# Kernel tuning notes

Hardware: AMD Instinct MI355X
Metric: run time of the kernel (lower is better)

Reference implementation:

```python
"""Two layers of a conditioned hybrid decoder trunk (post-norm with DeepNorm residual scaling).

Inputs:  x (BATCH, SEQ, D_MODEL) residual stream, c (BATCH, D_MODEL) per-sequence
conditioning vector, plus per-layer parameters stacked on a leading DEPTH axis.
Output:  (BATCH, SEQ, D_MODEL).

Each layer = [hybrid token-mixing sub-layer] then [squared-ReLU MLP sub-layer], each as
  x <- LayerNorm(ALPHA * x + gate(c) * sublayer(x * (1 + scale(c)) + shift(c))).
The token-mixing sub-layer runs three causal mixers in parallel off ONE combined input
projection: RWKV-7 time mixing (8 heads x 64), a Conformer convolution module (512 ch,
width-31 causal depthwise conv) and a multi-scale causal pooling mixer (4 groups x 128,
windows 2/4/8/16). Each branch is projected to D_MODEL, the three are merged by
per-channel sigmoid gates computed from the same input, then one output projection.
"""
import jax
import jax.numpy as jnp
from jax import lax

D_MODEL = 1024
BATCH = 8
SEQ = 8192
DEPTH = 2

RW_HEADS = 8
RW_HEAD = 64
RW = RW_HEADS * RW_HEAD
RW_LORA_W = 64
RW_LORA_A = 64
RW_LORA_G = 128
RW_LORA_V = 32
RW_GN_EPS = 64e-5
CV = 512
CONV_WIDTH = 31
POOL_WINDOWS = (2, 4, 8, 16)
N_POOL = len(POOL_WINDOWS)
PW = 512
PG = PW // N_POOL
N_BRANCH = 3
D_FF = 4 * D_MODEL
N_ADA = 6
LN_EPS = 1e-5
ALPHA = (2 * DEPTH) ** 0.25
BETA = (8 * DEPTH) ** -0.25

RW_SHIFT = 3 * RW + RW_LORA_W + RW_LORA_A + RW_LORA_G
CV_OFF = RW_SHIFT
PL_OFF = CV_OFF + 2 * CV
GT_OFF = PL_OFF + PW
C_MAIN = GT_OFF + N_BRANCH * D_MODEL


def _layernorm(x, g, b, eps=LN_EPS):
    xf = x.astype(jnp.float32)
    mu = xf.mean(-1, keepdims=True)
    var = jnp.square(xf - mu).mean(-1, keepdims=True)
    y = (xf - mu) * lax.rsqrt(var + eps)
    return (y * g.astype(jnp.float32) + b.astype(jnp.float32)).astype(x.dtype)


def _token_shift(z, mu):
    """RWKV token shift on projected columns: z_t + mu * (z_{t-1} - z_t), z_{-1} = 0."""
    prev = jnp.pad(z[:, :-1], ((0, 0), (1, 0), (0, 0)))
    return z + (prev - z) * mu


def _rwkv7_recurrence(r, w, k, v, a, b):
    """All inputs (B,S,H,N) float32. State S (B,H,N_v,N_k):
    S_t = S_{t-1} diag(w_t) + (S_{t-1} a_t) b_t^T + v_t k_t^T ;  y_t = S_t r_t."""
    Bn, S, H, N = r.shape

    def step(state, inp):
        r_t, w_t, k_t, v_t, a_t, b_t = inp
        sa = jnp.einsum('bhvk,bhk->bhv', state, a_t)
        state = (state * w_t[:, :, None, :] + sa[..., None] * b_t[:, :, None, :]
                 + v_t[..., None] * k_t[:, :, None, :])
        y_t = jnp.einsum('bhvk,bhk->bhv', state, r_t)
        return state, y_t

    s0 = jnp.zeros((Bn, H, N, N), jnp.float32)
    xs = tuple(jnp.moveaxis(t, 1, 0) for t in (r, w, k, v, a, b))
    _, y = lax.scan(step, s0, xs)
    return jnp.moveaxis(y, 0, 1)


def _rwkv7_branch(z, lv, v_first, w0, w2, a0, a2, g2, v0, v2, k_k, k_a, r_k, gn_g, gn_b, w_o):
    """z: token-shifted RWKV columns (B,S,RW_SHIFT); lv: value-residual LoRA input or None."""
    Bn, S, _ = z.shape
    f32 = jnp.float32
    r, k, v, lw, la, lg = jnp.split(
        z, [RW, 2 * RW, 3 * RW, 3 * RW + RW_LORA_W, 3 * RW + RW_LORA_W + RW_LORA_A], axis=-1)
    w_log = -jax.nn.softplus(-(w0 + jnp.tanh(lw) @ w2).astype(f32)) - 0.5
    decay = jnp.exp(-jnp.exp(w_log))
    a = jax.nn.sigmoid(a0 + la @ a2)
    g = jax.nn.sigmoid(lg) @ g2
    if v_first is None:
        v_first = v
    else:
        v = v + (v_first - v) * jax.nn.sigmoid(v0 + lv @ v2)

    def heads(t):
        return t.astype(f32).reshape(Bn, S, RW_HEADS, RW_HEAD)

    kk = heads(k * k_k)
    kk = kk / jnp.maximum(jnp.sqrt(jnp.sum(kk * kk, -1, keepdims=True)), 1e-12)
    a_h = heads(a)
    k_h = heads(k * (1 + (a - 1) * k_a))
    r_h = heads(r)
    v_h = heads(v)
    y = _rwkv7_recurrence(r_h, decay.reshape(Bn, S, RW_HEADS, RW_HEAD), k_h, v_h, -kk, kk * a_h)
    mu = y.mean(-1, keepdims=True)
    var = jnp.square(y - mu).mean(-1, keepdims=True)
    y = (y - mu) * lax.rsqrt(var + RW_GN_EPS)
    y = y.reshape(Bn, S, RW) * gn_g.astype(f32) + gn_b.astype(f32)
    bonus = jnp.sum(r_h * k_h * r_k.astype(f32), -1, keepdims=True) * v_h
    y = (y + bonus.reshape(Bn, S, RW)).astype(z.dtype) * g
    return y @ w_o, v_first


def _conv_branch(u, conv_w, conv_b, ln_g, ln_b, w_o):
    """Conformer convolution module: GLU -> causal depthwise conv -> LN -> swish -> pointwise."""
    val, gate = jnp.split(u, 2, axis=-1)
    h = val * jax.nn.sigmoid(gate)
    h = lax.conv_general_dilated(
        h, conv_w[:, None, :], window_strides=(1,),
        padding=((CONV_WIDTH - 1, 0),),
        dimension_numbers=('NWC', 'WIO', 'NWC'),
        feature_group_count=CV) + conv_b
    h = jax.nn.silu(_layernorm(h, ln_g, ln_b))
    return h @ w_o


def _pool_branch(p, lin_w, scale, w_o):
    """Causal multi-scale pooling: per group, trailing-window mean minus token, group linear map."""
    Bn, S, _ = p.shape
    pf = p.astype(jnp.float32)
    cs = jnp.cumsum(pf, axis=1)
    t1 = jnp.arange(1, S + 1, dtype=jnp.float32)[None, :, None]
    outs = []
    for gi, win in enumerate(POOL_WINDOWS):
        sl = slice(gi * PG, (gi + 1) * PG)
        csg = cs[..., sl]
        lower = jnp.pad(csg[:, :S - win], ((0, 0), (win, 0), (0, 0)))
        mean = (csg - lower) / jnp.minimum(t1, float(win))
        outs.append(mean - pf[..., sl])
    pooled = jnp.stack(outs, axis=2).astype(p.dtype)
    mixed = jnp.einsum('bsgc,gcd->bsgd', pooled, lin_w).reshape(Bn, S, PW)
    return (mixed * scale) @ w_o


def setup_inputs(seed: int = 0) -> dict:
    key = jax.random.key(seed)
    ks = iter(jax.random.split(key, 40))
    f32 = jnp.float32

    def nrm(shape, s):
        return jax.random.normal(next(ks), shape, f32) * s

    def unif(shape, lo, hi):
        return jax.random.uniform(next(ks), shape, f32, lo, hi)

    L, D, Lv = DEPTH, D_MODEL, DEPTH - 1
    return {
        "x": nrm((BATCH, SEQ, D), 1.0),
        "c": nrm((BATCH, D), 1.0),
        "ada_w": nrm((L, D, N_ADA * D), 0.5 * D ** -0.5),
        "ada_b": nrm((L, N_ADA * D), 0.02),
        "w_in": nrm((L, D, C_MAIN), D ** -0.5),
        "w_in_vres": nrm((Lv, D, RW_LORA_V), D ** -0.5),
        "shift_mu": unif((L, RW_SHIFT), 0.0, 1.0),
        "shift_mu_vres": unif((Lv, RW_LORA_V), 0.0, 1.0),
        "rw_w0": unif((L, RW), -5.0, -1.0),
        "rw_w2": nrm((L, RW_LORA_W, RW), 0.5 * RW_LORA_W ** -0.5),
        "rw_a0": nrm((L, RW), 0.1),
        "rw_a2": nrm((L, RW_LORA_A, RW), 0.5 * RW_LORA_A ** -0.5),
        "rw_g2": nrm((L, RW_LORA_G, RW), RW_LORA_G ** -0.5),
        "rw_v0": 1.0 + nrm((Lv, RW), 0.1),
        "rw_v2": nrm((Lv, RW_LORA_V, RW), 0.5 * RW_LORA_V ** -0.5),
        "rw_kk": 0.85 + nrm((L, RW), 0.05),
        "rw_ka": 1.0 + nrm((L, RW), 0.05),
        "rw_rk": nrm((L, RW_HEADS, RW_HEAD), 0.1),
        "rw_gn_g": 1.0 + nrm((L, RW), 0.05),
        "rw_gn_b": nrm((L, RW), 0.02),
        "rw_wo": nrm((L, RW, D), BETA * RW ** -0.5),
        "cv_w": nrm((L, CONV_WIDTH, CV), CONV_WIDTH ** -0.5),
        "cv_b": nrm((L, CV), 0.02),
        "cv_ln_g": 1.0 + nrm((L, CV), 0.05),
        "cv_ln_b": nrm((L, CV), 0.02),
        "cv_wo": nrm((L, CV, D), BETA * CV ** -0.5),
        "pl_w": nrm((L, N_POOL, PG, PG), PG ** -0.5),
        "pl_scale": 1.0 + nrm((L, PW), 0.1),
        "pl_wo": nrm((L, PW, D), BETA * PW ** -0.5),
        "w_out": nrm((L, D, D), BETA * D ** -0.5),
        "ln_m_g": 1.0 + nrm((L, D), 0.05),
        "ln_m_b": nrm((L, D), 0.02),
        "mlp_w1": nrm((L, D, D_FF), BETA * D ** -0.5),
        "mlp_w2": nrm((L, D_FF, D), BETA * D_FF ** -0.5),
        "ln_f_g": 1.0 + nrm((L, D), 0.05),
        "ln_f_b": nrm((L, D), 0.02),
    }


def reference(x, c, ada_w, ada_b, w_in, w_in_vres, shift_mu, shift_mu_vres,
              rw_w0, rw_w2, rw_a0, rw_a2, rw_g2, rw_v0, rw_v2, rw_kk, rw_ka, rw_rk,
              rw_gn_g, rw_gn_b, rw_wo, cv_w, cv_b, cv_ln_g, cv_ln_b, cv_wo,
              pl_w, pl_scale, pl_wo, w_out, ln_m_g, ln_m_b, mlp_w1, mlp_w2,
              ln_f_g, ln_f_b):
    Bn, S, D = x.shape
    cond = jax.nn.silu(c)
    v_first = None
    for l in range(DEPTH):
        ada = (cond @ ada_w[l] + ada_b[l])[:, None, :]
        sh_m, sc_m, gt_m, sh_f, sc_f, gt_f = jnp.split(ada, N_ADA, axis=-1)

        h = x * (1 + sc_m) + sh_m
        if l == 0:
            proj = h @ w_in[l]
            lv = None
        else:
            proj = h @ jnp.concatenate([w_in[l], w_in_vres[l - 1]], axis=1)
            lv = _token_shift(proj[..., C_MAIN:], shift_mu_vres[l - 1])
        z = _token_shift(proj[..., :RW_SHIFT], shift_mu[l])
        u = proj[..., CV_OFF:PL_OFF]
        p = proj[..., PL_OFF:GT_OFF]
        gates = jax.nn.sigmoid(proj[..., GT_OFF:C_MAIN]).reshape(Bn, S, N_BRANCH, D)

        y_rw, v_first = _rwkv7_branch(
            z, lv, v_first, rw_w0[l], rw_w2[l], rw_a0[l], rw_a2[l], rw_g2[l],
            rw_v0[l - 1] if l > 0 else None, rw_v2[l - 1] if l > 0 else None,
            rw_kk[l], rw_ka[l], rw_rk[l], rw_gn_g[l], rw_gn_b[l], rw_wo[l])
        y_cv = _conv_branch(u, cv_w[l], cv_b[l], cv_ln_g[l], cv_ln_b[l], cv_wo[l])
        y_pl = _pool_branch(p, pl_w[l], pl_scale[l], pl_wo[l])
        merged = gates[:, :, 0] * y_rw + gates[:, :, 1] * y_cv + gates[:, :, 2] * y_pl
        x = _layernorm(ALPHA * x + gt_m * (merged @ w_out[l]), ln_m_g[l], ln_m_b[l])

        h = x * (1 + sc_f) + sh_f
        y_ff = jnp.square(jax.nn.relu(h @ mlp_w1[l])) @ mlp_w2[l]
        x = _layernorm(ALPHA * x + gt_f * y_ff, ln_f_g[l], ln_f_b[l])
    return x
```

## Files before the change

kernel.hip:

```cpp
#include <hip/hip_runtime.h>
#include <hip/hip_cooperative_groups.h>
#include <cstdio>
#include <cstdint>
namespace cg = cooperative_groups;
__device__ __forceinline__ int opq_tid() { int t = threadIdx.x; asm volatile("" : "+v"(t)); return t; }
__device__ __forceinline__ int opq_bid() { int t = blockIdx.x; asm volatile("" : "+s"(t)); return t; }
__device__ __forceinline__ int opq_gdim() { int t = gridDim.x; asm volatile("" : "+s"(t)); return t; }
#ifndef DUPM
#define DUPM 0
#endif
#ifndef PHM
#define PHM 0x7fff
#endif
namespace pg8 {
#define PG8_LAS __attribute__((address_space(3)))
typedef unsigned short bf16_t;
typedef short bf16x8 __attribute__((ext_vector_type(8)));
typedef float f32x4 __attribute__((ext_vector_type(4)));
typedef unsigned u32x4 __attribute__((ext_vector_type(4)));
constexpr int BM = 256, BK = 64, HALF = 128, HTB = HALF * BK * 2  , STAGE_BYTES = 8 * HTB, NXCD = 8, WGM = 8;

__host__ __device__ __forceinline__ int lds_byte(int r, int c) { const int st = (r >> 4) * 2 + (c >> 5), rr = r & 15, cc = c & 31, ob = rr * 64 + cc * 2; return st * 1024 + (ob ^ (((ob >> 9) & 1) << 5)); }
__host__ __device__ __forceinline__ void stage_rc(int b, int& R, int& C) { const int st = b / 1024, sb = b % 1024, swz = sb ^ (((sb >> 9) & 1) << 5); R = (st >> 1) * 16 + swz / 64; C = (st & 1) * 32 + (swz % 64) / 2; }
__host__ __device__ __forceinline__ int perm32(int rho) { const int n = rho >> 4, i = rho & 15; return 8 * (i >> 2) + 4 * n + (i & 3); }
// ... 79 lines not shown
            if constexpr (SP2) {
            PG8_LDB(B0, 0, 0); PG8_LDB(B1, 0, 1); PG8_SCHED; PG8_LDA(At, 0, 0); PG8_STAGE(PG8_SA(1, 1), a1 + hstep, voffA);
            PG8_WAIT_V(8); PG8_WAIT_L(0); PG8_BAR; PG8_MMA(0, 0, At, B0); PG8_MMA(0, 1, At, B1); PG8_BAR; PG8_SCHED;
            PG8_LDA(At, 0, 1); PG8_STAGE(PG8_SB(0, 0), b2, voffB); PG8_STAGE(PG8_SB(0, 1), b2 + hstep, voffB); PG8_STAGE(PG8_SA(0, 0), a2, voffA);
            PG8_WAIT_V(8); PG8_WAIT_L(0); PG8_BAR; PG8_MMA(1, 0, At, B0); PG8_MMA(1, 1, At, B1); PG8_BAR; PG8_SCHED;
            PG8_LDB(B0, 1, 0); PG8_LDB(B1, 1, 1); PG8_SCHED; PG8_LDA(At, 1, 0); PG8_STAGE(PG8_SA(0, 1), a2 + hstep, voffA);
            PG8_WAIT_V(8); PG8_WAIT_L(0); PG8_BAR; PG8_MMA(0, 0, At, B0); PG8_MMA(0, 1, At, B1); PG8_BAR; PG8_SCHED;
            PG8_LDA(At, 1, 1); PG8_STAGE(PG8_SB(1, 0), b3, voffB); PG8_STAGE(PG8_SB(1, 1), b3 + hstep, voffB); PG8_STAGE(PG8_SA(1, 0), a3, voffA);
            PG8_WAIT_V(8); PG8_WAIT_L(0); PG8_BAR; PG8_MMA(1, 0, At, B0); PG8_MMA(1, 1, At, B1); PG8_BAR; PG8_SCHED;
            } else {
            PG8_LDB(B0, 0, 0); PG8_SCHED; PG8_LDA(At, 0, 0); PG8_STAGE(PG8_SA(1, 1), a1 + hstep, voffA);
            PG8_WAIT_L(8); PG8_BAR; PG8_WAIT_L(0); PG8_MMA(0, 0, At, B0); PG8_BAR; PG8_SCHED;
            PG8_LDB(B1, 0, 1); PG8_STAGE(PG8_SB(0, 0), b2, voffB);
            PG8_BAR; PG8_WAIT_L(0); PG8_MMA(0, 1, At, B1); PG8_BAR;
            PG8_LDA(At, 0, 1); PG8_STAGE(PG8_SA(0, 0), a2, voffA);
            PG8_BAR; PG8_WAIT_L(0); PG8_MMA(1, 0, At, B0); PG8_BAR; PG8_SCHED;
            PG8_STAGE(PG8_SB(0, 1), b2 + hstep, voffB);
            PG8_WAIT_V(6); PG8_BAR; PG8_MMA(1, 1, At, B1); PG8_BAR;
            PG8_LDB(B0, 1, 0); PG8_SCHED; PG8_LDA(At, 1, 0); PG8_STAGE(PG8_SA(0, 1), a2 + hstep, voffA);
            PG8_WAIT_L(8); PG8_BAR; PG8_WAIT_L(0); PG8_MMA(0, 0, At, B0); PG8_BAR; PG8_SCHED;
            PG8_LDB(B1, 1, 1); PG8_STAGE(PG8_SB(1, 0), b3, voffB);
            PG8_BAR; PG8_WAIT_L(0); PG8_MMA(0, 1, At, B1); PG8_BAR;
            PG8_LDA(At, 1, 1); PG8_STAGE(PG8_SA(1, 0), a3, voffA);
            PG8_BAR; PG8_WAIT_L(0); PG8_MMA(1, 0, At, B0); PG8_BAR; PG8_SCHED;
            PG8_STAGE(PG8_SB(1, 1), b3 + hstep, voffB);
            PG8_WAIT_V(6); PG8_BAR; PG8_MMA(1, 1, At, B1); PG8_BAR;
            }
        }
        if constexpr (ALIGN_EPI) { if (wr == 0) PG8_BAR; }
        if constexpr (!Epi::AFTER_DRAIN) { E(acc, cur, wr, wc, fr, fq); S.done(cur); }
        if (!has_next) break;
#pragma unroll
        for (int a = 0; a < 2; ++a)
#pragma unroll
            for (int b = 0; b < 2; ++b)
#pragma unroll
                for (int m = 0; m < 4; ++m)
#pragma unroll
                    for (int n = 0; n < 2; ++n) acc[a][b][m][n] = (f32x4){0.f, 0.f, 0.f, 0.f};
        cur = nxt; cA = nA; cB = nB; ++ui;
        if constexpr (ALIGN_EPI) { if (wr == 1) PG8_BAR; }
    }
    PG8_WAIT_V(0);
    if constexpr (!ALIGN_EPI) { if (wr == 0) PG8_BAR; }
    PG8_BAR;
    if constexpr (Epi::AFTER_DRAIN) { E.fused(acc, cur, wr, wc, fr, fq, lds, wid, lane); S.done(cur); }
#undef PG8_SA
#undef PG8_SB
#undef PG8_STAGE
#undef PG8_LDA
#undef PG8_LDB
#undef PG8_MMA
#undef PG8_WAIT_V
#undef PG8_WAIT_L
#undef PG8_BAR
#undef PG8_SCHED
}
}

#define LAS __attribute__((address_space(3)))
typedef unsigned short bf16;
typedef pg8::f32x4 f32x4;
typedef pg8::u32x4 u32x4;
typedef unsigned u32x2 __attribute__((ext_vector_type(2)));
using pg8::Unit;

constexpr int M = 65536, D = 1024, SEQ = 8192;
constexpr float ALPHA = 1.4142135623730951f;
constexpr float LN_EPS = 1e-5f, GN_EPS = 64e-5f;
constexpr int LDS_BYTES = 147456;

constexpr size_t MiB = (size_t)1 << 20;
constexpr size_t WS_ADAP = 1 * MiB, WS_ADA = 4 * MiB, WS_WLORA0 = 5 * MiB, WS_WLORA1 = 6 * MiB, WS_WINA0 = 8 * MiB, WS_WINA1 = 15 * MiB,
    WS_WG0 = 22 * MiB, WS_WG1 = 28 * MiB, WS_WBR0 = 34 * MiB, WS_WBR1 = 37 * MiB, WS_WOUT0 = 40 * MiB, WS_WOUT1 = 42 * MiB,
    WS_W1_0 = 44 * MiB, WS_W1_1 = 52 * MiB, WS_W2_0 = 60 * MiB, WS_W2_1 = 68 * MiB, WS_VFIRST = 76 * MiB, WS_H = 140 * MiB, WS_AR = 268 * MiB;
constexpr size_t AR_ZR = 0, AR_CG = 224 * MiB, AR_PL = 288 * MiB, AR_LV = 352 * MiB, AR_LO = 224 * MiB, AR_YCV = 480 * MiB, AR_POOL = 544 * MiB,
    AR_YRW = 608 * MiB, AR_LA = 672 * MiB, AR_P = 0, AR_HID = 0;
constexpr size_t WS_END = WS_AR + 720 * MiB;

struct Args { const float* in[36]; float* out; unsigned char* ws; };
typedef const Args __attribute__((address_space(4)))* ArgsP;
__device__ __forceinline__ ArgsP launder(ArgsP p) { asm volatile("" : "+s"(p)); return p; }

#define LDS_WAIT() asm volatile("s_waitcnt lgkmcnt(0)" ::: "memory")
__device__ __forceinline__ unsigned f2bf(float f) { unsigned u = __builtin_bit_cast(unsigned, f); return (u + 0x7fffu + ((u >> 16) & 1u)) >> 16; }
__device__ __forceinline__ unsigned pk2(float lo, float hi) { return pg8::cvt_pk_bf16(lo, hi); }
__device__ __forceinline__ float bflo(unsigned u) { return __uint_as_float(u << 16); }
__device__ __forceinline__ float bfhi(unsigned u) { return __uint_as_float(u & 0xffff0000u); }
__device__ __forceinline__ float bf1(unsigned short u) { return __uint_as_float(((unsigned)u) << 16); }
__device__ __forceinline__ float sigm(float x) { return 1.f / (1.f + __expf(-x)); }
__device__ __forceinline__ void unpack8(const u32x4 v, float (&o)[8]) { o[0] = bflo(v.x); o[1] = bfhi(v.x); o[2] = bflo(v.y); o[3] = bfhi(v.y); o[4] = bflo(v.z); o[5] = bfhi(v.z); o[6] = bflo(v.w); o[7] = bfhi(v.w); }
__device__ __forceinline__ u32x4 pack8(const float (&o)[8]) { u32x4 r; r.x = pk2(o[0], o[1]); r.y = pk2(o[2], o[3]); r.z = pk2(o[4], o[5]); r.w = pk2(o[6], o[7]); return r; }
__device__ __forceinline__ void load8f(const float* p, float (&o)[8]) { const f32x4 a = *(const f32x4*)p, b = *(const f32x4*)(p + 4); o[0] = a.x; o[1] = a.y; o[2] = a.z; o[3] = a.w; o[4] = b.x; o[5] = b.y; o[6] = b.z; o[7] = b.w; }
__device__ __forceinline__ float wave_sum(float v) {
#pragma unroll
    for (int o = 1; o < 64; o <<= 1) v += __shfl_xor(v, o);
    return v;
}
template <int CTRL> __device__ __forceinline__ float dppf(float x) { return __builtin_bit_cast(float, __builtin_amdgcn_update_dpp(0, __builtin_bit_cast(int, x), CTRL, 0xF, 0xF, true)); }
__device__ __forceinline__ float red4(float x) { x += dppf<0xB1>(x); x += dppf<0x4E>(x); return x; }
__device__ __forceinline__ float red8(float x) { x = red4(x); x += dppf<0x141>(x); return x; }
__device__ __forceinline__ float red16(float x) { x = red8(x); x += dppf<0x140>(x); return x; }

__device__ __forceinline__ void store8(bf16* p, const f32x4 v0, const f32x4 v1) {
    u32x4 w; w.x = pk2(v0[0], v0[1]); w.y = pk2(v0[2], v0[3]); w.z = pk2(v1[0], v1[1]); w.w = pk2(v1[2], v1[3]); *(u32x4*)p = w;
}
struct EpiG1 {
    static constexpr bool PERM = true, AFTER_DRAIN = false;
    bf16 *ZR, *CG, *PL, *LV;
    __device__ __forceinline__ void operator()(const f32x4 (&acc)[2][2][4][2], const Unit& u, int wr, int wc, int fr, int fq) const {
        const int row0 = u.pm * 256 + wr * 64 + fr, pn = u.pn, cin = wc * 32 + 8 * fq;
        if (pn < 7 || (pn >= 11 && pn < 13)) {
            bf16* base = pn < 7 ? ZR : PL; const int ldc = pn < 7 ? 1792 : 512, col0 = (pn < 7 ? pn : pn - 11) * 256 + cin;
#pragma unroll
            for (int ai = 0; ai < 2; ++ai)
#pragma unroll
                for (int m = 0; m < 4; ++m) { bf16* rp = base + (size_t)(row0 + ai * 128 + m * 16) * ldc + col0;
#pragma unroll
                    for (int bj = 0; bj < 2; ++bj) store8(rp + bj * 128, acc[ai][bj][m][0], acc[ai][bj][m][1]); }
        } else if (pn < 11) {
            const int col0 = (pn - 7) * 128 + cin;
#pragma unroll
            for (int ai = 0; ai < 2; ++ai)
#pragma unroll
                for (int m = 0; m < 4; ++m) { f32x4 h0, h1;
#pragma unroll
                    for (int i = 0; i < 4; ++i) { h0[i] = acc[ai][0][m][0][i] * sigm(acc[ai][1][m][0][i]); h1[i] = acc[ai][0][m][1][i] * sigm(acc[ai][1][m][1][i]); }
                    store8(CG + (size_t)(row0 + ai * 128 + m * 16) * 512 + col0, h0, h1); }
        } else {
            if (wc == 0) {
#pragma unroll
                for (int ai = 0; ai < 2; ++ai)
#pragma unroll
                    for (int m = 0; m < 4; ++m) store8(LV + (size_t)(row0 + ai * 128 + m * 16) * 32 + 8 * fq, acc[ai][0][m][0], acc[ai][0][m][1]);
            }
        }
    }
};
struct EpiLora {
    static constexpr bool PERM = true, AFTER_DRAIN = false;
    bf16* O; int ldc; const float *w0, *a0, *v0;
    __device__ __forceinline__ void operator()(const f32x4 (&acc)[2][2][4][2], const Unit& u, int wr, int wc, int fr, int fq) const {
        const int row0 = u.pm * 256 + wr * 64 + fr, type = u.pn >> 1, cin = wc * 32 + 8 * fq;
#pragma unroll
        for (int bj = 0; bj < 2; ++bj) {
            const int cb = u.pn * 256 + bj * 128 + cin, pc = cb & 511;
            f32x4 p0 = (f32x4){0.f, 0.f, 0.f, 0.f}, p1 = p0;
            if (type == 0) { p0 = *(const f32x4*)(w0 + pc); p1 = *(const f32x4*)(w0 + pc + 4); }
            else if (type == 1) { p0 = *(const f32x4*)(a0 + pc); p1 = *(const f32x4*)(a0 + pc + 4); }
            else if (type == 3) { p0 = *(const f32x4*)(v0 + pc); p1 = *(const f32x4*)(v0 + pc + 4); }
#pragma unroll
            for (int ai = 0; ai < 2; ++ai)
#pragma unroll
                for (int m = 0; m < 4; ++m) { f32x4 v0_ = acc[ai][bj][m][0] + p0, v1_ = acc[ai][bj][m][1] + p1;
                    if (type != 2) {
                        const float sc = type == 0 ? 0.60653065971f : 1.f;
#pragma unroll
                        for (int i = 0; i < 4; ++i) { v0_[i] = sc * sigm(v0_[i]); v1_[i] = sc * sigm(v1_[i]); } }
                    store8(O + (size_t)(row0 + ai * 128 + m * 16) * ldc + cb, v0_, v1_); }
        }
    }
};
template <int MODE  > struct EpiBf {
    static constexpr bool PERM = true, AFTER_DRAIN = false;
    bf16* O; int ldc;
    __device__ __forceinline__ void operator()(const f32x4 (&acc)[2][2][4][2], const Unit& u, int wr, int wc, int fr, int fq) const {
// ... 313 lines not shown
            f32x2 s0 = {0.f, 0.f}, s1 = {0.f, 0.f}; const int row = 4 * wave + (lane >> 4), seg = lane & 15;
            __syncthreads();
            for (int c = 0; c < 256; c += 2) { sc_scan(s0, s1, 0, row, seg, lane, lds); __syncthreads(); sc_scan(s0, s1, 1, row, seg, lane, lds); __syncthreads(); }
        } else {
            const int hl = tid - 256, cg = hl & 15, ch = h * 64 + 4 * cg, vc = h * 64 + 16 * rg + cg;
            const f32x4 mur = *(const f32x4*)(a->in[6] + l * 1792 + ch), muk = *(const f32x4*)(a->in[6] + l * 1792 + 512 + ch);
            const f32x4 kkc = *(const f32x4*)(a->in[15] + l * 512 + ch), kac = *(const f32x4*)(a->in[16] + l * 512 + ch);
            const float muv = a->in[6][l * 1792 + 1024 + vc];
            HSet SA, SB;
            sc_load(SA, 0, l, b, h, rg, hl, ZR, LO, ldlo, VF); sc_prep(SA, 0, 0, l, b, h, rg, hl, lds, VF, mur, muk, kkc, kac, muv);
            sc_load(SA, 1, l, b, h, rg, hl, ZR, LO, ldlo, VF); sc_load(SB, 2, l, b, h, rg, hl, ZR, LO, ldlo, VF);
            __syncthreads();
            for (int c = 0; c < 256; c += 2) {
                if (c > 0) sc_yred(c - 1, 1, b, h, rg, hl, lds, YRW);
                sc_prep(SA, c + 1, 1, l, b, h, rg, hl, lds, VF, mur, muk, kkc, kac, muv);
                if (DUPM & 32) { f32x4 m2 = mur; asm volatile("" : "+v"(m2) :: "memory"); sc_prep(SA, c + 1, 1, l, b, h, rg, hl, lds, VF, m2, muk, kkc, kac, muv); }
                sc_load(SA, c + 3, l, b, h, rg, hl, ZR, LO, ldlo, VF);
                __syncthreads();
                sc_yred(c, 0, b, h, rg, hl, lds, YRW);
                sc_prep(SB, c + 2, 0, l, b, h, rg, hl, lds, VF, mur, muk, kkc, kac, muv);
                if (DUPM & 32) { f32x4 m2 = mur; asm volatile("" : "+v"(m2) :: "memory"); sc_prep(SB, c + 2, 0, l, b, h, rg, hl, lds, VF, m2, muk, kkc, kac, muv); }
                sc_load(SB, c + 4, l, b, h, rg, hl, ZR, LO, ldlo, VF);
                __syncthreads();
            }
            sc_yred(255, 1, b, h, rg, hl, lds, YRW);
        }
        __syncthreads();
    }
}
__device__ __forceinline__ void post_phase(ArgsP a_, int l) {
    const ArgsP a = launder(a_);
    const int tid = opq_tid(), lane = tid & 63, wave = tid >> 6, gw = opq_bid() * 8 + wave, NGW = opq_gdim() * 8, c8 = 8 * lane;
    unsigned char* ar = a->ws + WS_AR;
    const bf16* ZR = (const bf16*)(ar + AR_ZR); const bf16* LO = (const bf16*)(ar + AR_LO); const int ldlo = l ? 2048 : 1536;
    const bf16* VF = (const bf16*)(a->ws + WS_VFIRST); bf16* YRW = (bf16*)(ar + AR_YRW);
    float mur[8], muk[8], muv[8], ka[8], rk[8], gng[8], gnb[8];
    load8f(a->in[6] + l * 1792 + c8, mur); load8f(a->in[6] + l * 1792 + 512 + c8, muk); load8f(a->in[6] + l * 1792 + 1024 + c8, muv);
    load8f(a->in[16] + l * 512 + c8, ka); load8f(a->in[17] + l * 512 + c8, rk); load8f(a->in[18] + l * 512 + c8, gng); load8f(a->in[19] + l * 512 + c8, gnb);
    for (int rb = gw; rb < 2048; rb += NGW)
        for (int rr = 0; rr < 32; ++rr) {
            const size_t m = (size_t)rb * 32 + rr; const int s = (int)(m & 8191);
            const bf16* zr = ZR + m * 1792 + c8; const bf16* lo = LO + m * ldlo + c8;
            float y[8], rt[8], kt[8], vt[8], rp[8], kp[8], vp[8], av[8], g[8];
            unpack8(*(const u32x4*)(YRW + m * 512 + c8), y);
            unpack8(*(const u32x4*)zr, rt); unpack8(*(const u32x4*)(zr + 512), kt); unpack8(*(const u32x4*)(zr + 1024), vt);
            if (s > 0) { unpack8(*(const u32x4*)(zr - 1792), rp); unpack8(*(const u32x4*)(zr - 1792 + 512), kp); unpack8(*(const u32x4*)(zr - 1792 + 1024), vp); }
            else {
#pragma unroll
                for (int i = 0; i < 8; ++i) { rp[i] = 0.f; kp[i] = 0.f; vp[i] = 0.f; } }
            unpack8(*(const u32x4*)(lo + 512), av); unpack8(*(const u32x4*)(lo + 1024), g);
            float bon = 0.f, sy = 0.f;
#pragma unroll
            for (int i = 0; i < 8; ++i) { const float r = rt[i] + (rp[i] - rt[i]) * mur[i], k = kt[i] + (kp[i] - kt[i]) * muk[i]; vt[i] = vt[i] + (vp[i] - vt[i]) * muv[i];
                bon += r * (k * (1.f + (av[i] - 1.f) * ka[i])) * rk[i]; sy += y[i]; }
            if (l) { float vm[8], vf[8]; unpack8(*(const u32x4*)(lo + 1536), vm); unpack8(*(const u32x4*)(VF + m * 512 + c8), vf);
#pragma unroll
                for (int i = 0; i < 8; ++i) vt[i] = vt[i] + (vf[i] - vt[i]) * vm[i]; }
            bon = red8(bon); const float mean = red8(sy) * (1.f / 64.f); float q = 0.f;
#pragma unroll
            for (int i = 0; i < 8; ++i) { y[i] -= mean; q += y[i] * y[i]; }
            const float rstd = 1.0f / sqrtf(red8(q) * (1.f / 64.f) + GN_EPS);
#pragma unroll
            for (int i = 0; i < 8; ++i) y[i] = (y[i] * rstd * gng[i] + gnb[i] + bon * vt[i]) * g[i];
            *(u32x4*)(YRW + m * 512 + c8) = pack8(y);
        }
}
__device__ __forceinline__ void combine_phase(ArgsP a_) {
    const ArgsP a = launder(a_);
    const int gt = opq_bid() * 512 + opq_tid(), NT = opq_gdim() * 512;
    const bf16* P = (const bf16*)(a->ws + WS_AR + AR_P); bf16* Hm = (bf16*)(a->ws + WS_H);
    for (int i = gt; i < M * 128; i += NT) { const size_t m = (size_t)(i >> 7); const int c8 = (i & 127) * 8; float p0[8], p1[8], p2[8];
        unpack8(*(const u32x4*)(P + m * 3072 + c8), p0); unpack8(*(const u32x4*)(P + m * 3072 + 1024 + c8), p1); unpack8(*(const u32x4*)(P + m * 3072 + 2048 + c8), p2);
#pragma unroll
        for (int q = 0; q < 8; ++q) p0[q] = (p0[q] + p1[q]) + p2[q];
        *(u32x4*)(Hm + m * 1024 + c8) = pack8(p0); }
}

#ifndef DUPM
#define DUPM 0
#endif
#ifndef PHM
#define PHM 0x7fff
#endif
__global__ void __launch_bounds__(512, 2) fwd_kernel(Args kargs) {
    extern __shared__ __attribute__((aligned(16))) unsigned char lds_raw[];
    LAS unsigned char* lds = (LAS unsigned char*)lds_raw;
    cg::grid_group grid = cg::this_grid();
    const ArgsP ak = (ArgsP)__builtin_amdgcn_kernarg_segment_ptr();

    if (PHM & 1) p0_phase(ak, lds); grid.sync();
    if (PHM & 2) p0b_phase(ak); grid.sync();
#pragma unroll 1
    for (int l = 0; l < 2; ++l) {
        if (PHM & 4) { const ArgsP a = launder(ak); const int G = opq_gdim(), bx = opq_bid(); unsigned char* ws = a->ws; unsigned char* ar = ws + WS_AR; bf16* H = (bf16*)(ws + WS_H); const float* adal = (const float*)(ws + WS_ADA) + l * 49152; (void)ar; (void)H; (void)adal;
          pg8::Gemm g{H, nullptr, nullptr, 0, (const bf16*)(ws + (l ? WS_WINA1 : WS_WINA0)), M, l ? 3584 : 3328, 1024};
          pg8::StaticOrder S; S.init(M, g.N, G, bx);
          EpiG1 E{(bf16*)(ar + AR_ZR), (bf16*)(ar + AR_CG), (bf16*)(ar + AR_PL), (bf16*)(ar + AR_LV)};
          pg8::gemm_phase<EpiG1, pg8::StaticOrder, true, true>(lds, g, S, E); }
        grid.sync();
        if (PHM & 8) prep_phase(ak, l, lds); grid.sync();
        if (DUPM & 1) { prep_phase(ak, l, lds); grid.sync(); }
        if (PHM & 16) { const ArgsP a = launder(ak); const int G = opq_gdim(), bx = opq_bid(); unsigned char* ws = a->ws; unsigned char* ar = ws + WS_AR; bf16* H = (bf16*)(ws + WS_H); const float* adal = (const float*)(ws + WS_ADA) + l * 49152; (void)ar; (void)H; (void)adal;
          pg8::Gemm g{(const bf16*)(ar + AR_LA), nullptr, nullptr, 0, (const bf16*)(ws + (l ? WS_WLORA1 : WS_WLORA0)), M, l ? 2048 : 1536, l ? 384 : 256};
          pg8::StaticOrder S; S.init(M, g.N, G, bx);
          EpiLora E{(bf16*)(ar + AR_LO), l ? 2048 : 1536, a->in[8] + l * 512, a->in[10] + l * 512, a->in[13]};
          pg8::gemm_phase<EpiLora, pg8::StaticOrder, true, true>(lds, g, S, E); }
        grid.sync();
        if (PHM & 32) scan_phase(ak, l, lds); grid.sync();
        if (DUPM & 16) { scan_phase(ak, l, lds); grid.sync(); }
        if (PHM & 64) post_phase(ak, l); grid.sync();
        if (DUPM & 2) { scan_phase(ak, l, lds); grid.sync(); post_phase(ak, l); grid.sync(); }
        if (DUPM & 4) { for (int q = 0; q < 16; ++q) grid.sync(); }
        if (PHM & 128) { const ArgsP a = launder(ak); const int G = opq_gdim(), bx = opq_bid(); unsigned char* ws = a->ws; unsigned char* ar = ws + WS_AR; bf16* H = (bf16*)(ws + WS_H); const float* adal = (const float*)(ws + WS_ADA) + l * 49152; (void)ar; (void)H; (void)adal;
          pg8::Gemm g{(const bf16*)(ar + AR_YRW), (const bf16*)(ar + AR_YCV), (const bf16*)(ar + AR_POOL), 4, (const bf16*)(ws + (l ? WS_WBR1 : WS_WBR0)), M, 3072, 512};
          pg8::StaticOrder S; S.init(M, g.N, G, bx);
          EpiBf<0> E{(bf16*)(ar + AR_P), 3072};
          pg8::gemm_phase<EpiBf<0>, pg8::StaticOrder, true, true>(lds, g, S, E); }
        grid.sync();
        if (PHM & 256) { const ArgsP a = launder(ak); const int G = opq_gdim(), bx = opq_bid(); unsigned char* ws = a->ws; unsigned char* ar = ws + WS_AR; bf16* H = (bf16*)(ws + WS_H); const float* adal = (const float*)(ws + WS_ADA) + l * 49152; (void)ar; (void)H; (void)adal;
          pg8::Gemm g{H, nullptr, nullptr, 0, (const bf16*)(ws + (l ? WS_WG1 : WS_WG0)), M, 3072, 1024};
          pg8::StaticOrder S; S.init(M, g.N, G, bx);
          EpiBf<2> E{(bf16*)(ar + AR_P), 3072};
          pg8::gemm_phase<EpiBf<2>, pg8::StaticOrder, true, true>(lds, g, S, E); }
        grid.sync();
        if (PHM & 512) combine_phase(ak); grid.sync();
        if (PHM & 1024) { const ArgsP a = launder(ak); const int G = opq_gdim(), bx = opq_bid(); unsigned char* ws = a->ws; unsigned char* ar = ws + WS_AR; bf16* H = (bf16*)(ws + WS_H); const float* adal = (const float*)(ws + WS_ADA) + l * 49152; (void)ar; (void)H; (void)adal;
          pg8::Gemm g{H, nullptr, nullptr, 0, (const bf16*)(ws + (l ? WS_WOUT1 : WS_WOUT0)), M, 1024, 1024};
          pg8::StaticOrder S; S.init(M, g.N, G, bx);
          EpiRes E{l ? (const float*)a->out : a->in[0], a->out, adal + 2 * 1024};
          pg8::gemm_phase<EpiRes, pg8::StaticOrder, true, true>(lds, g, S, E); }
        grid.sync();
        if (PHM & 2048) { const ArgsP a = launder(ak); const float* adal = (const float*)(a->ws + WS_ADA) + l * 49152;
          ln_phase(a->out, (bf16*)(a->ws + WS_H), a->in[30] + l * 1024, a->in[31] + l * 1024, adal + 3 * 1024, adal + 4 * 1024, true); }
        grid.sync();
        if (PHM & 4096) { const ArgsP a = launder(ak); const int G = opq_gdim(), bx = opq_bid(); unsigned char* ws = a->ws; unsigned char* ar = ws + WS_AR; bf16* H = (bf16*)(ws + WS_H); const float* adal = (const float*)(ws + WS_ADA) + l * 49152; (void)ar; (void)H; (void)adal;
          pg8::Gemm g{H, nullptr, nullptr, 0, (const bf16*)(ws + (l ? WS_W1_1 : WS_W1_0)), M, 4096, 1024};
          pg8::StaticOrder S; S.init(M, g.N, G, bx);
          EpiBf<1> E{(bf16*)(ar + AR_HID), 4096};
          pg8::gemm_phase<EpiBf<1>, pg8::StaticOrder, true, true>(lds, g, S, E); }
        grid.sync();
        if (PHM & 8192) { const ArgsP a = launder(ak); const int G = opq_gdim(), bx = opq_bid(); unsigned char* ws = a->ws; unsigned char* ar = ws + WS_AR; bf16* H = (bf16*)(ws + WS_H); const float* adal = (const float*)(ws + WS_ADA) + l * 49152; (void)ar; (void)H; (void)adal;
          pg8::Gemm g{(const bf16*)(ar + AR_HID), nullptr, nullptr, 0, (const bf16*)(ws + (l ? WS_W2_1 : WS_W2_0)), M, 1024, 4096};
          pg8::StaticOrder S; S.init(M, g.N, G, bx);
          EpiRes E{a->out, a->out, adal + 5 * 1024};
          pg8::gemm_phase<EpiRes, pg8::StaticOrder, true, true>(lds, g, S, E); }
        grid.sync();
        if (PHM & 16384) { const ArgsP a = launder(ak); const float* ada1 = (const float*)(a->ws + WS_ADA) + 49152;
          ln_phase(a->out, (bf16*)(a->ws + WS_H), a->in[34] + l * 1024, a->in[35] + l * 1024, ada1, ada1 + 1024, l == 0); }
        if (l == 0) grid.sync();
    }
}

extern "C" void kernel_launch(void* const* d_in, const int* in_sizes, int n_in, void* d_out, int out_size, void* d_ws, size_t ws_size, hipStream_t stream) {
    static int grid = 0;
    if (grid == 0) {
        if (n_in != 36 || out_size != M * D || ws_size < WS_END) { fprintf(stderr, "kernel_launch: unexpected shapes (n_in %d, out %d, ws %zu)\n", n_in, out_size, ws_size); grid = -1; return; }
        int dev = 0, cus = 0, per_cu = 0;
        hipGetDevice(&dev); hipDeviceGetAttribute(&cus, hipDeviceAttributeMultiprocessorCount, dev);
        hipFuncSetAttribute((const void*)fwd_kernel, hipFuncAttributeMaxDynamicSharedMemorySize, LDS_BYTES);
        hipOccupancyMaxActiveBlocksPerMultiprocessor(&per_cu, (const void*)fwd_kernel, 512, LDS_BYTES);
        (void)hipGetLastError();
        if (per_cu < 1) per_cu = 1;
        grid = cus;
        if (grid > 256) grid = 256;
    }
    if (grid < 0) return;
    Args ha{};
    for (int i = 0; i < 36; ++i) ha.in[i] = (const float*)d_in[i];
    ha.out = (float*)d_out; ha.ws = (unsigned char*)d_ws;
    void* params[] = {&ha};
    hipError_t e = hipLaunchCooperativeKernel((const void*)fwd_kernel, dim3(grid), dim3(512), params, LDS_BYTES, stream);
    if (e != hipSuccess) fprintf(stderr, "cooperative launch failed: %s (grid %d)\n", hipGetErrorString(e), grid);
}
```

Before: 9.062 ms.

## Replace cooperative grid.sync with hierarchical per-XCD atomic barrier

```diff
diff --git a/kernel.hip b/kernel.hip
--- a/kernel.hip
+++ b/kernel.hip
@@ -185,6 +185,73 @@
 typedef const Args __attribute__((address_space(4)))* ArgsP;
 __device__ __forceinline__ ArgsP launder(ArgsP p) { asm volatile("" : "+s"(p)); return p; }
 
+#define XB_TMO      128
+#define XB_XCNT(j)  (256  + 64 * (j))
+#define XB_XSUB(j)  (1280 + 64 * (j))
+#define XB_XGEN(j)  (2304 + 64 * (j))
+#define XB_TOP      3328
+#define XB_TOPGEN   3392
+#define XCD_BAR_WORDS 3456
+#define XB_SPIN_CAP (1u << 18)
+
+__device__ __forceinline__ unsigned xb_ld(unsigned* p)              { return __hip_atomic_load(p, __ATOMIC_RELAXED, __HIP_MEMORY_SCOPE_AGENT); }
+__device__ __forceinline__ unsigned xb_add(unsigned* p, unsigned v) { return __hip_atomic_fetch_add(p, v, __ATOMIC_RELAXED, __HIP_MEMORY_SCOPE_AGENT); }
+__device__ __forceinline__ unsigned xb_xcc_id() { return (unsigned)__builtin_amdgcn_s_getreg((3 << 11) | 20) & 0xFu; }
+#define XB_SPIN(cond, bar) do { unsigned _sp = 0; while (cond) { __builtin_amdgcn_s_sleep(1); \
+    if ((++_sp & 255u) == 0u) { if (xb_ld(&(bar)[XB_TMO])) break; if (_sp > XB_SPIN_CAP) { atomicAdd(&(bar)[XB_TMO], 1u); break; } } } } while (0)
+
+struct XcdBarrier {
+    unsigned* bar; unsigned x;
+    volatile LAS unsigned* st;
+};
+
+__device__ __forceinline__ XcdBarrier xcd_barrier_post(unsigned* bar, volatile LAS unsigned* st) {
+    XcdBarrier b; b.bar = bar; b.x = xb_xcc_id(); b.st = st;
+    if (threadIdx.x == 0) (void)xb_add(&bar[XB_XCNT(b.x)], 1u);
+    return b;
+}
+__device__ __forceinline__ void xcd_barrier_complete(unsigned* bar, unsigned x, unsigned& nloc, unsigned& nx) {
+    const unsigned G = gridDim.x * gridDim.y * gridDim.z;
+    unsigned sum, cnt, mine, sp = 0u;
+    for (;;) {
+        sum = 0u; cnt = 0u; mine = 0u;
+#pragma unroll
+        for (unsigned j = 0; j < 16; ++j) { const unsigned c = xb_ld(&bar[XB_XCNT(j)]); sum += c; cnt += (c > 0u) ? 1u : 0u; mine = (j == x) ? c : mine; }
+        if (sum == G) break;
+        __builtin_amdgcn_s_sleep(1);
+        if ((++sp & 255u) == 0u) { if (xb_ld(&bar[XB_TMO])) break; if (sp > XB_SPIN_CAP) { atomicAdd(&bar[XB_TMO], 1u); break; } }
+    }
+    nloc = mine > 0u ? mine : 1u; nx = cnt > 0u ? cnt : 1u;
+}
+
+__device__ __forceinline__ void xcd_barrier(const XcdBarrier& b) {
+    asm volatile("s_waitcnt vmcnt(0)" ::: "memory");
+    __syncthreads();
+    if (threadIdx.x == 0) {
+        unsigned* bar = b.bar;
+        __builtin_amdgcn_s_waitcnt(0);
+        unsigned nloc = b.st[0], nx = b.st[1];
+        if (nloc == 0u) { xcd_barrier_complete(bar, b.x, nloc, nx); b.st[0] = nloc; b.st[1] = nx; }
+        const unsigned old = xb_add(&bar[XB_XSUB(b.x)], 1u);
+        const unsigned gen = old / nloc;
+        if (old + 1u == (gen + 1u) * nloc) {
+            __builtin_amdgcn_fence(__ATOMIC_RELEASE, "agent");
+            asm volatile("s_waitcnt vmcnt(0)" ::: "memory");
+            const unsigned og = xb_add(&bar[XB_TOP], 1u);
+            const unsigned tg = og / nx;
+            if (og + 1u == (tg + 1u) * nx) xb_add(&bar[XB_TOPGEN], 1u);
+            else XB_SPIN(xb_ld(&bar[XB_TOPGEN]) == tg, bar);
+            __builtin_amdgcn_fence(__ATOMIC_ACQUIRE, "agent");
+            xb_add(&bar[XB_XGEN(b.x)], 1u);
+            asm volatile("s_waitcnt vmcnt(0)" ::: "memory");
+        } else {
+            XB_SPIN(xb_ld(&bar[XB_XGEN(b.x)]) == gen, bar);
+            __builtin_amdgcn_fence(__ATOMIC_ACQUIRE, "agent");
+            asm volatile("s_waitcnt vmcnt(0)" ::: "memory");
+        }
+    }
+    __syncthreads();
+}
 #define LDS_WAIT() asm volatile("s_waitcnt lgkmcnt(0)" ::: "memory")
 __device__ __forceinline__ unsigned f2bf(float f) { unsigned u = __builtin_bit_cast(unsigned, f); return (u + 0x7fffu + ((u >> 16) & 1u)) >> 16; }
 __device__ __forceinline__ unsigned pk2(float lo, float hi) { return pg8::cvt_pk_bf16(lo, hi); }
@@ -664,14 +731,17 @@
 #ifndef PHM
 #define PHM 0x7fff
 #endif
+#define GSYNC() do { XcdBarrier b_; b_.bar = (unsigned*)(launder(ak)->ws) + 1024; b_.x = xb_xcc_id(); b_.st = (volatile LAS unsigned*)(lds + LDS_BYTES - 64); xcd_barrier(b_); } while (0)
 __global__ void __launch_bounds__(512, 2) fwd_kernel(Args kargs) {
     extern __shared__ __attribute__((aligned(16))) unsigned char lds_raw[];
     LAS unsigned char* lds = (LAS unsigned char*)lds_raw;
     cg::grid_group grid = cg::this_grid();
+    { volatile LAS unsigned* st0 = (volatile LAS unsigned*)(lds + LDS_BYTES - 64); if (threadIdx.x == 0) { st0[0] = 0u; st0[1] = 0u; } __syncthreads(); }
+    (void)xcd_barrier_post((unsigned*)(launder((ArgsP)__builtin_amdgcn_kernarg_segment_ptr())->ws) + 1024, (volatile LAS unsigned*)(lds + LDS_BYTES - 64));
     const ArgsP ak = (ArgsP)__builtin_amdgcn_kernarg_segment_ptr();
 
     if (PHM & 1) p0_phase(ak, lds); grid.sync();
-    if (PHM & 2) p0b_phase(ak); grid.sync();
+    if (PHM & 2) p0b_phase(ak); GSYNC();
 #pragma unroll 1
     for (int l = 0; l < 2; ++l) {
         if (PHM & 4) { const ArgsP a = launder(ak); const int G = opq_gdim(), bx = opq_bid(); unsigned char* ws = a->ws; unsigned char* ar = ws + WS_AR; bf16* H = (bf16*)(ws + WS_H); const float* adal = (const float*)(ws + WS_ADA) + l * 49152; (void)ar; (void)H; (void)adal;
@@ -679,57 +749,57 @@
           pg8::StaticOrder S; S.init(M, g.N, G, bx);
           EpiG1 E{(bf16*)(ar + AR_ZR), (bf16*)(ar + AR_CG), (bf16*)(ar + AR_PL), (bf16*)(ar + AR_LV)};
           pg8::gemm_phase<EpiG1, pg8::StaticOrder, true, true>(lds, g, S, E); }
-        grid.sync();
-        if (PHM & 8) prep_phase(ak, l, lds); grid.sync();
-        if (DUPM & 1) { prep_phase(ak, l, lds); grid.sync(); }
+        GSYNC();
+        if (PHM & 8) prep_phase(ak, l, lds); GSYNC();
+        if (DUPM & 1) { prep_phase(ak, l, lds); GSYNC(); }
         if (PHM & 16) { const ArgsP a = launder(ak); const int G = opq_gdim(), bx = opq_bid(); unsigned char* ws = a->ws; unsigned char* ar = ws + WS_AR; bf16* H = (bf16*)(ws + WS_H); const float* adal = (const float*)(ws + WS_ADA) + l * 49152; (void)ar; (void)H; (void)adal;
           pg8::Gemm g{(const bf16*)(ar + AR_LA), nullptr, nullptr, 0, (const bf16*)(ws + (l ? WS_WLORA1 : WS_WLORA0)), M, l ? 2048 : 1536, l ? 384 : 256};
           pg8::StaticOrder S; S.init(M, g.N, G, bx);
           EpiLora E{(bf16*)(ar + AR_LO), l ? 2048 : 1536, a->in[8] + l * 512, a->in[10] + l * 512, a->in[13]};
           pg8::gemm_phase<EpiLora, pg8::StaticOrder, true, true>(lds, g, S, E); }
-        grid.sync();
-        if (PHM & 32) scan_phase(ak, l, lds); grid.sync();
-        if (DUPM & 16) { scan_phase(ak, l, lds); grid.sync(); }
-        if (PHM & 64) post_phase(ak, l); grid.sync();
-        if (DUPM & 2) { scan_phase(ak, l, lds); grid.sync(); post_phase(ak, l); grid.sync(); }
-        if (DUPM & 4) { for (int q = 0; q < 16; ++q) grid.sync(); }
+        GSYNC();
+        if (PHM & 32) scan_phase(ak, l, lds); GSYNC();
+        if (DUPM & 16) { scan_phase(ak, l, lds); GSYNC(); }
+        if (PHM & 64) post_phase(ak, l); GSYNC();
+        if (DUPM & 2) { scan_phase(ak, l, lds); GSYNC(); post_phase(ak, l); GSYNC(); }
+        if (DUPM & 4) { for (int q = 0; q < 16; ++q) GSYNC(); }
         if (PHM & 128) { const ArgsP a = launder(ak); const int G = opq_gdim(), bx = opq_bid(); unsigned char* ws = a->ws; unsigned char* ar = ws + WS_AR; bf16* H = (bf16*)(ws + WS_H); const float* adal = (const float*)(ws + WS_ADA) + l * 49152; (void)ar; (void)H; (void)adal;
           pg8::Gemm g{(const bf16*)(ar + AR_YRW), (const bf16*)(ar + AR_YCV), (const bf16*)(ar + AR_POOL), 4, (const bf16*)(ws + (l ? WS_WBR1 : WS_WBR0)), M, 3072, 512};
           pg8::StaticOrder S; S.init(M, g.N, G, bx);
           EpiBf<0> E{(bf16*)(ar + AR_P), 3072};
           pg8::gemm_phase<EpiBf<0>, pg8::StaticOrder, true, true>(lds, g, S, E); }
-        grid.sync();
+        GSYNC();
         if (PHM & 256) { const ArgsP a = launder(ak); const int G = opq_gdim(), bx = opq_bid(); unsigned char* ws = a->ws; unsigned char* ar = ws + WS_AR; bf16* H = (bf16*)(ws + WS_H); const float* adal = (const float*)(ws + WS_ADA) + l * 49152; (void)ar; (void)H; (void)adal;
           pg8::Gemm g{H, nullptr, nullptr, 0, (const bf16*)(ws + (l ? WS_WG1 : WS_WG0)), M, 3072, 1024};
           pg8::StaticOrder S; S.init(M, g.N, G, bx);
           EpiBf<2> E{(bf16*)(ar + AR_P), 3072};
           pg8::gemm_phase<EpiBf<2>, pg8::StaticOrder, true, true>(lds, g, S, E); }
-        grid.sync();
-        if (PHM & 512) combine_phase(ak); grid.sync();
+        GSYNC();
+        if (PHM & 512) combine_phase(ak); GSYNC();
         if (PHM & 1024) { const ArgsP a = launder(ak); const int G = opq_gdim(), bx = opq_bid(); unsigned char* ws = a->ws; unsigned char* ar = ws + WS_AR; bf16* H = (bf16*)(ws + WS_H); const float* adal = (const float*)(ws + WS_ADA) + l * 49152; (void)ar; (void)H; (void)adal;
           pg8::Gemm g{H, nullptr, nullptr, 0, (const bf16*)(ws + (l ? WS_WOUT1 : WS_WOUT0)), M, 1024, 1024};
           pg8::StaticOrder S; S.init(M, g.N, G, bx);
           EpiRes E{l ? (const float*)a->out : a->in[0], a->out, adal + 2 * 1024};
           pg8::gemm_phase<EpiRes, pg8::StaticOrder, true, true>(lds, g, S, E); }
-        grid.sync();
+        GSYNC();
         if (PHM & 2048) { const ArgsP a = launder(ak); const float* adal = (const float*)(a->ws + WS_ADA) + l * 49152;
           ln_phase(a->out, (bf16*)(a->ws + WS_H), a->in[30] + l * 1024, a->in[31] + l * 1024, adal + 3 * 1024, adal + 4 * 1024, true); }
-        grid.sync();
+        GSYNC();
         if (PHM & 4096) { const ArgsP a = launder(ak); const int G = opq_gdim(), bx = opq_bid(); unsigned char* ws = a->ws; unsigned char* ar = ws + WS_AR; bf16* H = (bf16*)(ws + WS_H); const float* adal = (const float*)(ws + WS_ADA) + l * 49152; (void)ar; (void)H; (void)adal;
           pg8::Gemm g{H, nullptr, nullptr, 0, (const bf16*)(ws + (l ? WS_W1_1 : WS_W1_0)), M, 4096, 1024};
           pg8::StaticOrder S; S.init(M, g.N, G, bx);
           EpiBf<1> E{(bf16*)(ar + AR_HID), 4096};
           pg8::gemm_phase<EpiBf<1>, pg8::StaticOrder, true, true>(lds, g, S, E); }
-        grid.sync();
+        GSYNC();
         if (PHM & 8192) { const ArgsP a = launder(ak); const int G = opq_gdim(), bx = opq_bid(); unsigned char* ws = a->ws; unsigned char* ar = ws + WS_AR; bf16* H = (bf16*)(ws + WS_H); const float* adal = (const float*)(ws + WS_ADA) + l * 49152; (void)ar; (void)H; (void)adal;
           pg8::Gemm g{(const bf16*)(ar + AR_HID), nullptr, nullptr, 0, (const bf16*)(ws + (l ? WS_W2_1 : WS_W2_0)), M, 1024, 4096};
           pg8::StaticOrder S; S.init(M, g.N, G, bx);
           EpiRes E{a->out, a->out, adal + 5 * 1024};
           pg8::gemm_phase<EpiRes, pg8::StaticOrder, true, true>(lds, g, S, E); }
-        grid.sync();
+        GSYNC();
         if (PHM & 16384) { const ArgsP a = launder(ak); const float* ada1 = (const float*)(a->ws + WS_ADA) + 49152;
           ln_phase(a->out, (bf16*)(a->ws + WS_H), a->in[34] + l * 1024, a->in[35] + l * 1024, ada1, ada1 + 1024, l == 0); }
-        if (l == 0) grid.sync();
+        if (l == 0) GSYNC();
     }
 }
 
@@ -747,6 +817,7 @@
         if (grid > 256) grid = 256;
     }
     if (grid < 0) return;
+    if (hipMemsetAsync(d_ws, 0, 65536, stream) != hipSuccess) { fprintf(stderr, "kernel_launch: memset failed\n"); return; }
     Args ha{};
     for (int i = 0; i < 36; ++i) ha.in[i] = (const float*)d_in[i];
     ha.out = (float*)d_out; ha.ws = (unsigned char*)d_ws;
```

Measured after the change: 8.757 ms. 1.03x faster.
